# Kernel tuning notes

Hardware: AMD Instinct MI355X
Metric: run time of the kernel (lower is better)

## Reference

```python
import math
import jax, jax.numpy as jnp
from jax import lax
import numpy as np

D_MODEL = 1024
BATCH = 4
SEQ = 4096
DEPTH = 1
DEC_BATCH = 32
DEC_SEQ = 4
PAST_LEN = 8192
PAGE_SIZE = 128

HEAD_DIM = 64
NSA_HEADS = 8
NSA_KV_HEADS = 2
NSA_GROUP = NSA_HEADS // NSA_KV_HEADS
CMP_LEN = 32
CMP_STRIDE = 16
CMP_RATIO = CMP_LEN // CMP_STRIDE
CMP_HIDDEN = 64
SLC_BLOCK = 64
SLC_RATIO = SLC_BLOCK // CMP_STRIDE
N_SELECT = 16
WINDOW = 512
Q_BLOCK = 128
N_KV_SLOTS = 6
GLA_HEADS = 4
GLA_DK = 64
GLA_DV = 128
GLA_LOWRANK = 16
GLA_NORMALIZER = 16.0
GLA_CHUNK = 32
N_BUCKETS = 32
MAX_DISTANCE = 128
D_FF = ((8 * D_MODEL + 767) // 768) * 256
D_PLE = 256
EPS = 1e-6
NEG_INF = -1e30
FORCED_SCORE = 1e9

NSA_Q_DIM = NSA_HEADS * HEAD_DIM
NSA_KV_DIM = N_KV_SLOTS * NSA_KV_HEADS * HEAD_DIM
NSA_GATE_DIM = 3 * NSA_HEADS
GLA_QK_DIM = GLA_HEADS * GLA_DK
GLA_V_DIM = GLA_HEADS * GLA_DV
MIX_WIDTH = NSA_Q_DIM + GLA_V_DIM
IN_SPLITS = (NSA_Q_DIM, NSA_KV_DIM, NSA_GATE_DIM, GLA_QK_DIM, GLA_QK_DIM, GLA_V_DIM, GLA_LOWRANK, GLA_V_DIM)
IN_DIM = sum(IN_SPLITS)


def rmsnorm(x, g):
    xf = x.astype(jnp.float32)
    xf = xf * lax.rsqrt(jnp.mean(xf * xf, axis=-1, keepdims=True) + EPS)
    return xf.astype(x.dtype) * g


def t5_bucket(dist):
    n = jnp.maximum(dist, 0)
    max_exact = N_BUCKETS // 2
    nf = jnp.maximum(n, 1).astype(jnp.float32)
    large = max_exact + (jnp.log(nf / max_exact) / math.log(MAX_DISTANCE / max_exact)
                         * (N_BUCKETS - max_exact)).astype(jnp.int32)
    large = jnp.minimum(large, N_BUCKETS - 1)
    return jnp.where(n < max_exact, n, large)


def split_projection(xn, w_in):
    B, T, _ = xn.shape
    offs = np.cumsum(IN_SPLITS)[:-1].tolist()
    q_n, kv, gt, q_g, k_g, v_g, lr, g_g = jnp.split(xn @ w_in, offs, axis=-1)
    q_n = q_n.reshape(B, T, NSA_KV_HEADS, NSA_GROUP, HEAD_DIM)
    kv = kv.reshape(B, T, N_KV_SLOTS, NSA_KV_HEADS, HEAD_DIM)
    gt = jax.nn.sigmoid(gt).reshape(B, T, 3, NSA_KV_HEADS, NSA_GROUP, 1)
    q_g = q_g.reshape(B, T, GLA_HEADS, GLA_DK) * (GLA_DK ** -0.5)
    k_g = k_g.reshape(B, T, GLA_HEADS, GLA_DK)
    v_g = v_g.reshape(B, T, GLA_HEADS, GLA_DV)
    g_g = g_g.reshape(B, T, GLA_HEADS, GLA_DV)
    return q_n, kv, gt, q_g, k_g, v_g, lr, g_g


def compress_rows(rows, pe, w1, w2):
    B, T, G, HD = rows.shape
    nb = T // CMP_STRIDE
    sub = rows[:, :nb * CMP_STRIDE].reshape(B, nb, CMP_STRIDE, G, HD)
    pe_r = pe.reshape(CMP_RATIO, CMP_STRIDE, HD)
    w1_r = w1.reshape(CMP_RATIO, CMP_STRIDE, HD, CMP_HIDDEN)
    n_cmp = nb - CMP_RATIO + 1
    h = sum(jnp.einsum('bnsgd,sdh->bngh', sub[:, j:j + n_cmp] + pe_r[j][:, None, :], w1_r[j])
            for j in range(CMP_RATIO))
    return jnp.einsum('bngh,hd->bngd', jax.nn.gelu(h), w2)


def nsa_query_block(q, pos, k_cmp, v_cmp, k_slc, v_slc, rel_bias):
    B, Q, G, R, _ = q.shape
    scale = HEAD_DIM ** -0.5
    n_cmp = k_cmp.shape[1]
    n_slc = k_slc.shape[2]
    blk_end = jnp.arange(n_cmp, dtype=jnp.int32) * CMP_STRIDE + (CMP_LEN - 1)
    dist_c = pos[:, None] - blk_end[None, :]
    vis_c = (dist_c >= 0)[None, :, :, None, None]
    bias_c = rel_bias[t5_bucket(dist_c)].reshape(Q, n_cmp, G, R)
    s_c = jnp.einsum('bqgrd,bngd->bqngr', q, k_cmp).astype(jnp.float32) * scale + bias_c
    p_c = jax.nn.softmax(jnp.where(vis_c, s_c, NEG_INF), axis=2) * vis_c
    o_cmp = jnp.einsum('bqngr,bngd->bqgrd', p_c.astype(v_cmp.dtype), v_cmp)
    imp = jnp.swapaxes(p_c.sum(-1), 2, 3)
    lead = CMP_RATIO - 1
    total = SLC_RATIO * n_slc + lead
    imp = jnp.pad(imp, ((0, 0), (0, 0), (0, 0), (lead, total - lead - n_cmp)))
    span = SLC_RATIO * (n_slc - 1) + 1
    imp_slc = sum(imp[..., m - n + lead: m - n + lead + span: SLC_RATIO]
                  for m in range(SLC_RATIO) for n in range(CMP_RATIO))
    blk = jnp.arange(n_slc, dtype=jnp.int32)[None, :]
    cur = (pos // SLC_BLOCK)[:, None]
    vis_s = blk * SLC_BLOCK <= pos[:, None]
    forced = (blk == 0) | (blk == cur) | (blk == cur - 1)
    score = jnp.where(forced[None, :, None], FORCED_SCORE,
                      jnp.where(vis_s[None, :, None], imp_slc, -1.0))
    n_sel = min(N_SELECT, n_slc)
    _, idx = lax.top_k(score, n_sel)
    b_idx = jnp.arange(B)[:, None, None, None]
    g_idx = jnp.arange(G)[None, None, :, None]
    n_keys = n_sel * SLC_BLOCK
    ks = k_slc[b_idx, g_idx, idx].reshape(B, Q, G, n_keys, HEAD_DIM)
    vs = v_slc[b_idx, g_idx, idx].reshape(B, Q, G, n_keys, HEAD_DIM)
    key_pos = (idx[..., None] * SLC_BLOCK + jnp.arange(SLC_BLOCK, dtype=jnp.int32)).reshape(B, Q, G, n_keys)
    dist_s = pos[None, :, None, None] - key_pos
    table_g = rel_bias.reshape(N_BUCKETS, G, R).transpose(1, 0, 2)
    bias_s = table_g[g_idx, t5_bucket(dist_s)]
    s_s = jnp.einsum('bqgrd,bqgkd->bqgkr', q, ks).astype(jnp.float32) * scale + bias_s
    p_s = jax.nn.softmax(jnp.where((dist_s >= 0)[..., None], s_s, NEG_INF), axis=3)
    o_slc = jnp.einsum('bqgkr,bqgkd->bqgrd', p_s.astype(vs.dtype), vs)
    return o_cmp, o_slc


def nsa_global(q, pos, rows, cmp_pe, cmp_w1, cmp_w2, rel_bias, q_block):
    B, T = rows.shape[:2]
    k_cmp = compress_rows(rows[:, :, 0], cmp_pe[0], cmp_w1[0], cmp_w2[0])
    v_cmp = compress_rows(rows[:, :, 1], cmp_pe[1], cmp_w1[1], cmp_w2[1])
    n_slc = -(-T // SLC_BLOCK)
    slc = jnp.pad(rows[:, :, 2:4], ((0, 0), (0, n_slc * SLC_BLOCK - T), (0, 0), (0, 0), (0, 0)))
    slc = slc.reshape(B, n_slc, SLC_BLOCK, 2, NSA_KV_HEADS, HEAD_DIM).transpose(3, 0, 4, 1, 2, 5)
    Q = q.shape[1]
    nqb = Q // q_block
    qb = jnp.swapaxes(q.reshape(B, nqb, q_block, NSA_KV_HEADS, NSA_GROUP, HEAD_DIM), 0, 1)
    pb = pos.reshape(nqb, q_block)
    o_cmp, o_slc = lax.map(
        lambda a: nsa_query_block(a[0], a[1], k_cmp, v_cmp, slc[0], slc[1], rel_bias), (qb, pb))
    o_cmp = jnp.swapaxes(o_cmp, 0, 1).reshape(B, Q, NSA_KV_HEADS, NSA_GROUP, HEAD_DIM)
    o_slc = jnp.swapaxes(o_slc, 0, 1).reshape(B, Q, NSA_KV_HEADS, NSA_GROUP, HEAD_DIM)
    return o_cmp, o_slc


def window_attend(q, k, v, q_pos, k_pos, rel_bias):
    B, N, Q, G, R, _ = q.shape
    K = k.shape[2]
    dist = q_pos[:, :, None] - k_pos[:, None, :]
    valid = ((dist >= 0) & (dist < WINDOW) & (k_pos[:, None, :] >= 0))[None, :, :, :, None, None]
    bias = rel_bias[t5_bucket(dist)].reshape(N, Q, K, G, R)
    s = jnp.einsum('bnqgrd,bnkgd->bnqkgr', q, k).astype(jnp.float32) * (HEAD_DIM ** -0.5) + bias
    p = jax.nn.softmax(jnp.where(valid, s, NEG_INF), axis=3)
    return jnp.einsum('bnqkgr,bnkgd->bnqgrd', p.astype(v.dtype), v)


def gla_chunked(q, k, v, log_a, s0):
    B, T, H, _ = q.shape
    DV = v.shape[-1]
    C = min(GLA_CHUNK, T)
    nc = -(-T // C)
    pad = nc * C - T

    def blocks(a):
        a = jnp.pad(a.astype(jnp.float32), ((0, 0), (0, pad), (0, 0), (0, 0)))
        return jnp.swapaxes(a.reshape(B, nc, C, H, a.shape[-1]), 0, 1)

    causal = jnp.tril(jnp.ones((C, C), dtype=bool))

    def step(S, blk):
        qc, kc, vc, ac = blk
        b = jnp.cumsum(ac, axis=1)
        qe = qc * jnp.exp(b)
        ke = kc * jnp.exp(-b)
        att = jnp.where(causal, jnp.einsum('bihd,bjhd->bhij', qe, ke), 0.0)
        o = jnp.einsum('bhij,bjhv->bihv', att, vc) + jnp.einsum('bihd,bhdv->bihv', qe, S)
        b_last = b[:, -1]
        kd = kc * jnp.exp(b_last[:, None] - b)
        S = S * jnp.exp(b_last)[..., None] + jnp.einsum('bjhd,bjhv->bhdv', kd, vc)
        return S, o

    S, o = lax.scan(step, s0.astype(jnp.float32), (blocks(q), blocks(k), blocks(v), blocks(log_a)))
    o = jnp.swapaxes(o, 0, 1).reshape(B, nc * C, H, DV)[:, :T]
    return o, S


def gla_branch(q_g, k_g, v_g, lr, w_gk, b_gk, s0):
    B, T = q_g.shape[:2]
    log_a = jax.nn.log_sigmoid((lr @ w_gk + b_gk).astype(jnp.float32)) / GLA_NORMALIZER
    o, S = gla_chunked(q_g, k_g, v_g, log_a.reshape(B, T, GLA_HEADS, GLA_DK), s0)
    return o.astype(q_g.dtype), S


def mixer_output(o_cmp, o_slc, o_win, gates, o_gla, g_gla, gla_norm, w_o):
    B, T = o_cmp.shape[:2]
    o_nsa = (gates[:, :, 0] * o_cmp + gates[:, :, 1] * o_slc + gates[:, :, 2] * o_win).reshape(B, T, NSA_Q_DIM)
    o_g = (rmsnorm(o_gla, gla_norm) * jax.nn.silu(g_gla)).reshape(B, T, GLA_V_DIM)
    return jnp.concatenate([o_nsa, o_g], axis=-1) @ w_o


def mix_prompt(xn, w_in, cmp_pe, cmp_w1, cmp_w2, w_gk, b_gk, gla_norm, w_o, rel_bias):
    B, T, _ = xn.shape
    q_n, kv, gates, q_g, k_g, v_g, lr, g_g = split_projection(xn, w_in)
    pos = jnp.arange(T, dtype=jnp.int32)
    o_cmp, o_slc = nsa_global(q_n, pos, kv[:, :, :4], cmp_pe, cmp_w1, cmp_w2, rel_bias, min(Q_BLOCK, T))
    nb = T // Q_BLOCK
    nwb = WINDOW // Q_BLOCK
    wk = jnp.pad(kv[:, :, 4:], ((0, 0), (nwb * Q_BLOCK, 0), (0, 0), (0, 0), (0, 0)))
    wk = wk.reshape(B, nb + nwb, Q_BLOCK, 2, NSA_KV_HEADS, HEAD_DIM)
    band = jnp.concatenate([wk[:, j:j + nb] for j in range(nwb + 1)], axis=2)
    k_pos = (jnp.arange(nb, dtype=jnp.int32)[:, None] - nwb) * Q_BLOCK + jnp.arange((nwb + 1) * Q_BLOCK, dtype=jnp.int32)[None, :]
    o_win = window_attend(q_n.reshape(B, nb, Q_BLOCK, NSA_KV_HEADS, NSA_GROUP, HEAD_DIM),
                          band[:, :, :, 0], band[:, :, :, 1], pos.reshape(nb, Q_BLOCK), k_pos, rel_bias)
    o_win = o_win.reshape(B, T, NSA_KV_HEADS, NSA_GROUP, HEAD_DIM)
    s0 = jnp.zeros((B, GLA_HEADS, GLA_DK, GLA_DV), jnp.float32)
    o_gla, s_new = gla_branch(q_g, k_g, v_g, lr, w_gk, b_gk, s0)
    out = mixer_output(o_cmp, o_slc, o_win, gates, o_gla, g_g, gla_norm, w_o)
# ... rest of the reference not shown
```

## Files before the change

kernel.hip:

```cpp
#include <hip/hip_runtime.h>
#include <cstdio>
#include <cstdint>

constexpr int DM = 1024, TP = 16384, TS = 128, MTOT = TP + TS, MPAD = 16640, SEQ = 4096, NBATCH = 4, DBATCH = 32, DSEQ = 4, PAST = 8192;
constexpr int NPROJ = 3072, DFF = 2816, DPLE = 256, NGU = 2 * DFF;
constexpr int C_QN = 0, C_KV = 512, C_WIN = 1024, C_GT = 1280, C_QG = 1304, C_KG = 1560, C_VG = 1816, C_LR = 2328, C_GG = 2344, NIN = 2856;
constexpr float EPS = 1e-6f;
constexpr size_t O_Y = 0, O_KV = (size_t)MTOT * 1024, O_WINP = O_KV + (size_t)MTOT * 512, O_WINS = O_WINP + 4 * 512 * 256,
                 O_GLAP = O_WINS + (size_t)32 * 512 * 256, O_GLAS = O_GLAP + 4 * 4 * 64 * 128, O_END = O_GLAS + (size_t)32 * 4 * 64 * 128;
namespace pg8 {
#define PG8_LAS __attribute__((address_space(3)))
typedef unsigned short bf16_t;
typedef short bf16x8 __attribute__((ext_vector_type(8)));
typedef float f32x4 __attribute__((ext_vector_type(4)));
typedef unsigned u32x4 __attribute__((ext_vector_type(4)));
constexpr int BM = 256, BK = 64, HALF = 128, HTB = HALF * BK * 2  , STAGE_BYTES = 8 * HTB, NXCD = 8, WGM = 8;

__host__ __device__ __forceinline__ int lds_byte(int r, int c) { const int st = (r >> 4) * 2 + (c >> 5), rr = r & 15, cc = c & 31, ob = rr * 64 + cc * 2; return st * 1024 + (ob ^ (((ob >> 9) & 1) << 5)); }
__host__ __device__ __forceinline__ void stage_rc(int b, int& R, int& C) { const int st = b / 1024, sb = b % 1024, swz = sb ^ (((sb >> 9) & 1) << 5); R = (st >> 1) * 16 + swz / 64; C = (st & 1) * 32 + (swz % 64) / 2; }
__host__ __device__ __forceinline__ int perm32(int rho) { const int n = rho >> 4, i = rho & 15; return 8 * (i >> 2) + 4 * n + (i & 3); }

struct Unit { int pm, pn; };
struct Gemm { const bf16_t* A; const bf16_t* Bt; int M, N, K; };

// ... 921 lines not shown
        for (int dq = 0; dq < 4; ++dq) {
            bf16x8 bf;
            if (SAMPLE) bf = __builtin_bit_cast(bf16x8, pack_f32x8(crow + (size_t)s * 512 + dq * 16));
            else bf = *(const bf16x8*)(prow + (size_t)s * NPROJ + dq * 16);
#pragma unroll
            for (int j = 0; j < 2; ++j)
#pragma unroll
                for (int ht = 0; ht < 2; ++ht) { const bf16x8 af = *(const bf16x8*)(w1p + (size_t)ht * 32 * 2048 + j * 1024 + s * 64 + dq * 16);
                    acc[j][ht] = __builtin_amdgcn_mfma_f32_32x32x16_bf16(af, bf, acc[j][ht], 0, 0, 0); }
        }
    }
    const float* c1p = (const float*)(A.ws + WS_C1) + slot * 64;
    bf16x8 xb[2][2];
#pragma unroll
    for (int ht = 0; ht < 2; ++ht) {
        float xv[16];
#pragma unroll
        for (int r = 0; r < 16; ++r) { const int hid = 32 * ht + (r & 3) + 8 * (r >> 2) + 4 * h;
            const float c1 = c1p[hid];
            const float h1 = __shfl(acc[1][ht][r], (lane & 32) | ((r32 + 1) & 31));
            xv[r] = gelu_tanh(acc[0][ht][r] + h1 + c1); }
#pragma unroll
        for (int s = 0; s < 2; ++s) { v4u pw; pw.x = cvtpk(xv[8 * s], xv[8 * s + 1]); pw.y = cvtpk(xv[8 * s + 2], xv[8 * s + 3]); pw.z = cvtpk(xv[8 * s + 4], xv[8 * s + 5]); pw.w = cvtpk(xv[8 * s + 6], xv[8 * s + 7]); xb[ht][s] = __builtin_bit_cast(bf16x8, pw); }
    }
    const bf16* W2 = (const bf16*)(A.ws + WS_WC2) + (size_t)slot * 64 * 64;
    f32x16 oo[2];
#pragma unroll
    for (int dt = 0; dt < 2; ++dt) {
        oo[dt] = f32x16{};
#pragma unroll
        for (int ht = 0; ht < 2; ++ht)
#pragma unroll
            for (int s = 0; s < 2; ++s) { const bf16* wp = W2 + (size_t)(32 * dt + r32) * 64 + 32 * ht + 16 * s + 4 * h;
                const v2u lo = *(const v2u*)wp, hi = *(const v2u*)(wp + 8); const v4u af = {lo.x, lo.y, hi.x, hi.y};
                oo[dt] = __builtin_amdgcn_mfma_f32_32x32x16_bf16(__builtin_bit_cast(bf16x8, af), xb[ht][s], oo[dt], 0, 0, 0); }
    }
    const int nblk = SAMPLE ? 511 : 255;
    if (r32 < 31 && sb < nblk && sbok) {
        bf16* dst = (bf16*)(A.ws + (SAMPLE ? (slot ? WS_VCS : WS_KCS) : (slot ? WS_VCP : WS_KCP))) + ((size_t)(b * nsb + sb) * 2 + g) * 64;
#pragma unroll
        for (int dt = 0; dt < 2; ++dt)
#pragma unroll
            for (int rq = 0; rq < 4; ++rq) { v2u wv; wv.x = cvtpk(oo[dt][4 * rq], oo[dt][4 * rq + 1]); wv.y = cvtpk(oo[dt][4 * rq + 2], oo[dt][4 * rq + 3]); *(v2u*)(dst + 32 * dt + 8 * rq + 4 * h) = wv; }
    }
}

__device__ __forceinline__ float log_sigmoid(float x) { return fminf(x, 0.f) - __logf(1.0f + __expf(-fabsf(x))); }
constexpr int G_QE = 0, G_KE = 8192, G_KDT = 16384, G_V = 24576, G_ST = 40960, G_LR = 73728, G_SEG = 77824, G_DEC = 79872, G_END = 80128;
__device__ __forceinline__ int sw128(int row, int ch) { return row * 128 + ((ch ^ ((row >> 1) & 7)) << 4); }

__device__ __forceinline__ void gla_local(const Frame& F, const Args& A, LAS unsigned char* sh, int unit) {
    const int b = unit >> 6, hh = (unit >> 4) & 3, sc = unit & 15;
    const int lane = opaque(F.lane), w = F.wave, tid = w * 64 + lane, r32 = lane & 31, h = lane >> 5;
    const bf16* PROJ = (const bf16*)(A.ws + WS_PROJ);
    const size_t tok0 = (size_t)b * SEQ + 256 * sc;
    const int c = lane;
    float wg[16];
#pragma unroll
    for (int r = 0; r < 16; ++r) wg[r] = A.in[13][r * 256 + hh * 64 + c];
    const float bg = A.in[14][hh * 64 + c];
    float Bprev = 0.f;
    const int dvt = w >> 1, it = w & 1;
    f32x16 accS = {};
    const int i16 = lane & 15, tq = i16 >> 2, tp = i16 & 3, g1 = (lane >> 4) & 1;
    const int vcol = ((4 * (dvt ^ tq) + 2 * g1 + (tp >> 1)) << 4) + (tp & 1) * 8;
    __syncthreads();
#pragma unroll 1
    for (int n = 0; n < 4; ++n) {
        const size_t tb = tok0 + 64 * n;
        { const int trow = tid >> 3, pr = tid & 7; const unsigned lw = *(const unsigned*)(PROJ + (tb + trow) * NPROJ + C_LR + 2 * pr);
          LAS float* lr = (LAS float*)(sh + G_LR); lr[trow * 16 + 2 * pr] = bflo(lw); lr[trow * 16 + 2 * pr + 1] = bfhi(lw);
#pragma unroll
          for (int k2 = 0; k2 < 2; ++k2) { const int ch = pr * 2 + k2; const v4u vv = *(const v4u*)(PROJ + (tb + trow) * NPROJ + C_VG + hh * 128 + ch * 8);
              *(LAS v4u*)(sh + G_V + trow * 256 + ((ch ^ ((trow & 3) << 2)) << 4)) = vv; } }
        __syncthreads();
        float cum[8], qv[8], kv[8];
        { LAS const float* lr = (LAS const float*)(sh + G_LR); float run = 0.f;
#pragma unroll
          for (int k = 0; k < 8; ++k) { const int i = 8 * w + k; float x = bg;
#pragma unroll
              for (int r = 0; r < 16; ++r) x += lr[i * 16 + r] * wg[r];
              run += log_sigmoid(x) * (1.0f / 16.0f); cum[k] = run;
              qv[k] = 0.125f * bf2f(PROJ[(tb + i) * NPROJ + C_QG + hh * 64 + c]); kv[k] = bf2f(PROJ[(tb + i) * NPROJ + C_KG + hh * 64 + c]); }
          ((LAS float*)(sh + G_SEG))[w * 64 + c] = run; }
        __syncthreads();
        { LAS const float* seg = (LAS const float*)(sh + G_SEG); float pre = 0.f, tot = 0.f;
#pragma unroll
          for (int g_ = 0; g_ < 8; ++g_) { const float sv = seg[g_ * 64 + c]; tot += sv; if (g_ < w) pre += sv; }
          const float eB = __expf(Bprev);
          unsigned kdw[4];
#pragma unroll
          for (int k = 0; k < 8; ++k) { const int i = 8 * w + k; const float bb = pre + cum[k];
              const float qe = qv[k] * __expf(bb), ke = kv[k] * __expf(-bb), kd = kv[k] * __expf(tot - bb);
              *(LAS unsigned short*)(sh + G_QE + sw128(i, c >> 3) + (c & 7) * 2) = (unsigned short)f2bf(qe);
              *(LAS unsigned short*)(sh + G_KE + sw128(i, c >> 3) + (c & 7) * 2) = (unsigned short)f2bf(ke);
              ((bf16*)(A.ws + WS_QB))[(tb + i) * 256 + hh * 64 + c] = (bf16)f2bf(qe * eB);
              if (k & 1) kdw[k >> 1] |= f2bf(kd) << 16; else kdw[k >> 1] = f2bf(kd); }
          *(LAS v4u*)(sh + G_KDT + sw128(c, w)) = (v4u){kdw[0], kdw[1], kdw[2], kdw[3]};
          if (w == 0) ((LAS float*)(sh + G_DEC))[c] = __expf(tot);
          Bprev += tot; }
        __syncthreads();
        LAS const unsigned char* qeb = sh + G_QE; LAS const unsigned char* keb = sh + G_KE; LAS const unsigned char* vbase = sh + G_V;
        bf16x8 qfr[4];
#pragma unroll
        for (int ks = 0; ks < 4; ++ks) qfr[ks] = *(LAS const bf16x8*)(qeb + sw128(32 * it + r32, 2 * ks + h));
        f32x16 oT = {};
#pragma unroll
        for (int jt = 0; jt < 2; ++jt) {
            if (jt <= it) {
                f32x16 s = {};
#pragma unroll
                for (int ks = 0; ks < 4; ++ks) { const bf16x8 kf = *(LAS const bf16x8*)(keb + sw128(32 * jt + r32, 2 * ks + h)); s = __builtin_amdgcn_mfma_f32_32x32x16_bf16(kf, qfr[ks], s, 0, 0, 0); }
                if (jt == it) {
#pragma unroll
                    for (int r = 0; r < 16; ++r) { const int j = (r & 3) + 8 * (r >> 2) + 4 * h; if (j > r32) s[r] = 0.f; }
                }
#pragma unroll
                for (int s2 = 0; s2 < 2; ++s2) {
                    v4u pw; pw.x = cvtpk(s[8 * s2], s[8 * s2 + 1]); pw.y = cvtpk(s[8 * s2 + 2], s[8 * s2 + 3]); pw.z = cvtpk(s[8 * s2 + 4], s[8 * s2 + 5]); pw.w = cvtpk(s[8 * s2 + 6], s[8 * s2 + 7]);
                    const int row = 32 * jt + 16 * s2 + 4 * h + tq;
                    const s16x4 lo = vtr(vbase + row * 256 + vcol), hi = vtr(vbase + (row + 8) * 256 + vcol);
                    const bf16x8 vf = {lo[0], lo[1], lo[2], lo[3], hi[0], hi[1], hi[2], hi[3]};
                    oT = __builtin_amdgcn_mfma_f32_32x32x16_bf16(vf, __builtin_bit_cast(bf16x8, pw), oT, 0, 0, 0);
                }
            }
        }
        if (n > 0) {
            LAS const unsigned char* stb = sh + G_ST + (n & 1) * 16384;
#pragma unroll
            for (int ks = 0; ks < 4; ++ks) { const bf16x8 sf = *(LAS const bf16x8*)(stb + sw128(32 * dvt + r32, 2 * ks + h)); oT = __builtin_amdgcn_mfma_f32_32x32x16_bf16(sf, qfr[ks], oT, 0, 0, 0); }
        }
        { float* op = (float*)(A.ws + WS_OLOC) + (tb + 32 * it + r32) * 512 + hh * 128 + 32 * dvt + 4 * h;
#pragma unroll
          for (int rq = 0; rq < 4; ++rq) *(f32x4*)(op + 8 * rq) = (f32x4){oT[4 * rq], oT[4 * rq + 1], oT[4 * rq + 2], oT[4 * rq + 3]}; }
        { const float dec = ((LAS const float*)(sh + G_DEC))[32 * it + r32];
#pragma unroll
          for (int r = 0; r < 16; ++r) accS[r] *= dec;
#pragma unroll
          for (int ks = 0; ks < 4; ++ks) {
              const bf16x8 kdf = *(LAS const bf16x8*)(sh + G_KDT + sw128(32 * it + r32, 2 * ks + h));
              const int row = 16 * ks + 8 * h + tq;
              const s16x4 lo = vtr(vbase + row * 256 + vcol), hi = vtr(vbase + (row + 4) * 256 + vcol);
              const bf16x8 vf = {lo[0], lo[1], lo[2], lo[3], hi[0], hi[1], hi[2], hi[3]};
              accS = __builtin_amdgcn_mfma_f32_32x32x16_bf16(vf, kdf, accS, 0, 0, 0);
          }
          LAS unsigned char* stn = sh + G_ST + ((n + 1) & 1) * 16384; const int d = 32 * it + r32;
#pragma unroll
          for (int r = 0; r < 16; ++r) { const int dv = 32 * dvt + (r & 3) + 8 * (r >> 2) + 4 * h; *(LAS unsigned short*)(stn + sw128(dv, d >> 3) + (d & 7) * 2) = (unsigned short)f2bf(accS[r]); } }
        __syncthreads();
    }
    { float* up = (float*)(A.ws + WS_USC) + (size_t)unit * 8192; const int d = 32 * it + r32;
#pragma unroll
      for (int r = 0; r < 16; ++r) { const int dv = 32 * dvt + (r & 3) + 8 * (r >> 2) + 4 * h; up[dv * 64 + d] = accS[r]; }
      if (w == 0) ((float*)(A.ws + WS_DSC))[unit * 64 + c] = __expf(Bprev); }
}

__device__ __forceinline__ void gla_out(const Frame& F, const Args& A, LAS unsigned char* sh, int unit) {
    const int b = unit >> 6, hh = (unit >> 4) & 3, sc = unit & 15;
    const int lane = opaque(F.lane), w = F.wave, tid = w * 64 + lane, r32 = lane & 31, h = lane >> 5;
    const bf16* PROJ = (const bf16*)(A.ws + WS_PROJ);
    const size_t tok0 = (size_t)b * SEQ + 256 * sc;
    const int d4 = (tid & 15) * 4, dvr = tid >> 4;
    f32x4 S[4];
#pragma unroll
    for (int k = 0; k < 4; ++k) S[k] = (f32x4){0.f, 0.f, 0.f, 0.f};
    const float* U0 = (const float*)(A.ws + WS_USC) + (size_t)(unit - sc) * 8192; const float* D0 = (const float*)(A.ws + WS_DSC) + (size_t)(unit - sc) * 64;
#pragma unroll 1
    for (int s = 0; s < sc; ++s) { const f32x4 dd = *(const f32x4*)(D0 + s * 64 + d4);
#pragma unroll
        for (int k = 0; k < 4; ++k) { const f32x4 u = *(const f32x4*)(U0 + (size_t)s * 8192 + (32 * k + dvr) * 64 + d4); S[k] = S[k] * dd + u; } }
    __syncthreads();
#pragma unroll
    for (int k = 0; k < 4; ++k) { const int dv = 32 * k + dvr; v2u wv; wv.x = pk2(S[k].x, S[k].y); wv.y = pk2(S[k].z, S[k].w);
        *(LAS v2u*)(sh + sw128(dv, d4 >> 3) + (d4 & 7) * 2) = wv; }
    if (sc == 15) {
        const f32x4 dd = *(const f32x4*)(D0 + 15 * 64 + d4); float* op = A.out + O_GLAP + (size_t)(b * 4 + hh) * 8192;
#pragma unroll
        for (int k = 0; k < 4; ++k) { const int dv = 32 * k + dvr; const f32x4 u = *(const f32x4*)(U0 + (size_t)15 * 8192 + dv * 64 + d4); const f32x4 e = S[k] * dd + u;
            op[(d4 + 0) * 128 + dv] = e.x; op[(d4 + 1) * 128 + dv] = e.y; op[(d4 + 2) * 128 + dv] = e.z; op[(d4 + 3) * 128 + dv] = e.w; }
    }
    __syncthreads();
    const size_t tok = tok0 + 32 * w + r32;
    f32x16 acc[4];
#pragma unroll
    for (int t = 0; t < 4; ++t) acc[t] = f32x16{};
#pragma unroll
    for (int ks = 0; ks < 4; ++ks) { const bf16x8 qb = *(const bf16x8*)((const bf16*)(A.ws + WS_QB) + tok * 256 + hh * 64 + 16 * ks + 8 * h);
#pragma unroll
        for (int t = 0; t < 4; ++t) { const bf16x8 sf = *(LAS const bf16x8*)(sh + sw128(32 * t + r32, 2 * ks + h)); acc[t] = __builtin_amdgcn_mfma_f32_32x32x16_bf16(sf, qb, acc[t], 0, 0, 0); } }
    const float* ol = (const float*)(A.ws + WS_OLOC) + tok * 512 + hh * 128;
    float ss = 0.f;
#pragma unroll
    for (int t = 0; t < 4; ++t)
#pragma unroll
        for (int rq = 0; rq < 4; ++rq) { const f32x4 v = *(const f32x4*)(ol + 32 * t + 8 * rq + 4 * h);
#pragma unroll
            for (int e = 0; e < 4; ++e) { acc[t][4 * rq + e] += v[e]; ss += acc[t][4 * rq + e] * acc[t][4 * rq + e]; } }
    ss += __shfl_xor(ss, 32);
    const float rstd = 1.0f / sqrtf(ss * (1.0f / 128.0f) + EPS);
    const float* gn = A.in[15]; const bf16* gg = PROJ + tok * NPROJ + C_GG + hh * 128;
    bf16* dst = (bf16*)(A.ws + WS_MIX) + tok * 1024 + 512 + hh * 128;
#pragma unroll
    for (int t = 0; t < 4; ++t)
#pragma unroll
        for (int rq = 0; rq < 4; ++rq) { const int dv0 = 32 * t + 8 * rq + 4 * h; const f32x4 gnv = *(const f32x4*)(gn + dv0); const v2u gw = *(const v2u*)(gg + dv0);
            const float gv[4] = {bflo(gw.x), bfhi(gw.x), bflo(gw.y), bfhi(gw.y)}; float y[4];
#pragma unroll
            for (int e = 0; e < 4; ++e) y[e] = acc[t][4 * rq + e] * rstd * gnv[e] * gv[e] / (1.0f + __expf(-gv[e]));
            v2u ov; ov.x = cvtpk(y[0], y[1]); ov.y = cvtpk(y[2], y[3]); *(v2u*)(dst + dv0) = ov; }
}

__device__ __forceinline__ void gla_sample(const Frame& F, const Args& A, LAS unsigned char* sh, int unit) {
    const int b = unit >> 2, hh = unit & 3, tid = F.wave * 64 + opaque(F.lane);
    const bf16* PROJ = (const bf16*)(A.ws + WS_PROJ);
    LAS float* la = (LAS float*)sh;
    LAS float* qs = la + 256;
    LAS float* ks = qs + 256;
    LAS float* op = ks + 256;
    LAS float* of = op + 2048;
    __syncthreads();
    if (tid < 256) { const int t = tid >> 6, c = tid & 63; const size_t tok = (size_t)TP + b * 4 + t; float x = A.in[14][hh * 64 + c];
#pragma unroll
        for (int r = 0; r < 16; ++r) x += bf2f(PROJ[tok * NPROJ + C_LR + r]) * A.in[13][r * 256 + hh * 64 + c];
        la[tid] = __expf(log_sigmoid(x) * (1.0f / 16.0f)); qs[tid] = 0.125f * bf2f(PROJ[tok * NPROJ + C_QG + hh * 64 + c]); ks[tid] = bf2f(PROJ[tok * NPROJ + C_KG + hh * 64 + c]); }
    __syncthreads();
    const int dv = tid & 127, cg = tid >> 7;
    const float* s0 = A.in[4] + (size_t)(b * 4 + hh) * 8192;
    float S[16];
#pragma unroll
    for (int k = 0; k < 16; ++k) S[k] = s0[(16 * cg + k) * 128 + dv];
#pragma unroll
    for (int t = 0; t < 4; ++t) { const float vv = bf2f(PROJ[((size_t)TP + b * 4 + t) * NPROJ + C_VG + hh * 128 + dv]); float o = 0.f;
#pragma unroll
        for (int k = 0; k < 16; ++k) { const int c = 16 * cg + k; S[k] = la[t * 64 + c] * S[k] + ks[t * 64 + c] * vv; o += qs[t * 64 + c] * S[k]; }
        op[(cg * 4 + t) * 128 + dv] = o; }
    float* so = A.out + O_GLAS + (size_t)(b * 4 + hh) * 8192;
#pragma unroll
    for (int k = 0; k < 16; ++k) so[(16 * cg + k) * 128 + dv] = S[k];
    __syncthreads();
    { const int t = tid >> 7; of[t * 128 + dv] = (op[(0 * 4 + t) * 128 + dv] + op[(1 * 4 + t) * 128 + dv]) + (op[(2 * 4 + t) * 128 + dv] + op[(3 * 4 + t) * 128 + dv]); }
    __syncthreads();
    { const int t = tid >> 7; float ss = 0.f;
      for (int k = 0; k < 128; ++k) { const float v = of[t * 128 + k]; ss += v * v; }
      const float rstd = 1.0f / sqrtf(ss * (1.0f / 128.0f) + EPS); const size_t tok = (size_t)TP + b * 4 + t;
      const float gv = bf2f(PROJ[tok * NPROJ + C_GG + hh * 128 + dv]);
      const float y = of[t * 128 + dv] * rstd * A.in[15][dv] * gv / (1.0f + __expf(-gv));
      ((bf16*)(A.ws + WS_MIX))[tok * 1024 + 512 + hh * 128 + dv] = (bf16)f2bf(y); }
}

#ifdef PROBE_PHASE
#define PREP(k) ((PROBE_PHASE) == (k) ? 2 : 1)
#else
#define PREP(k) 1
#endif
__device__ __forceinline__ void phase2(const Frame& F, const Args& A) {
    LAS unsigned char* sh = F.lds;
    _Pragma("unroll 1") for (int rep = 0; rep < PREP(21); ++rep) { const int gw = F.vcu * NWAVES + F.wave, NGW = F.G * NWAVES; constexpr int NJP = 4 * 2 * 2 * 9, NJS = 32 * 2 * 2 * 17;
      for (int job = gw; job < NJP + NJS; job += NGW) {
          if (job >= NJS) { const int j = job - NJS; const int grp = j % 9, g = (j / 9) & 1, slot = (j / 18) & 1, b = j / 36;
#ifndef SKIP_CMP
 cmp_job<false>(A, b, slot, g, grp, opaque(F.lane));
#endif
 }
          else { const int grp = job % 17, g = (job / 17) & 1, slot = (job / 34) & 1, b = job / 68;
#ifndef SKIP_CMP
 cmp_job<true>(A, b, slot, g, grp, opaque(F.lane));
#endif
 }
      } }
    #ifndef SKIP_GLAL
    _Pragma("unroll 1") for (int rep = 0; rep < PREP(22); ++rep) for (int u = F.vcu; u < 256; u += F.G) gla_local(F, A, sh, u);
#endif
    #ifndef SKIP_GLAS
    _Pragma("unroll 1") for (int rep = 0; rep < PREP(24); ++rep) for (int u = F.vcu; u < 128; u += F.G) gla_sample(F, A, sh, u);
#endif
    __syncthreads();
    attn_fill_lut((LAS float*)(sh + AT_LUT), A.in[24], F.tid);
    __syncthreads();
    _Pragma("unroll 1") for (int rep = 0; rep < PREP(23); ++rep) for (int p = F.vcu; p < 256; p += F.G) { const int bg = p >> 5, s = p & 31;
#ifndef SKIP_WIN
 win_unit(F, A, sh, bg >> 1, bg & 1, 63 - s); win_unit(F, A, sh, bg >> 1, bg & 1, s);
#endif
 }
}
__device__ __forceinline__ void phase3(const Frame& F, const Args& A) {
    LAS unsigned char* sh = F.lds;
    #ifndef SKIP_GLAO
    _Pragma("unroll 1") for (int rep = 0; rep < PREP(31); ++rep) for (int u = F.vcu; u < 256; u += F.G) gla_out(F, A, sh, u);
#endif
    __syncthreads();
    attn_fill_lut((LAS float*)(sh + AT_LUT), A.in[24], F.tid);
    __syncthreads();
    #ifndef SKIP_SAMP
    _Pragma("unroll 1") for (int rep = 0; rep < PREP(32); ++rep) for (int u = F.vcu; u < 64; u += F.G) samp_unit(F, A, sh, u >> 1, u & 1);
#endif
    _Pragma("unroll 1") for (int rep = 0; rep < PREP(33); ++rep) for (int p = F.vcu; p < 256; p += F.G) { const int bg = p >> 5, s = p & 31;
#ifndef SKIP_NSA
 nsa_unit(F, A, sh, bg >> 1, bg & 1, 63 - s); nsa_unit(F, A, sh, bg >> 1, bg & 1, s);
#endif
 }
}

template <class Epi>
__device__ __forceinline__ void skinny_phase(const Frame& F, const bf16* Act, int lda, const bf16* Bt, int K, int njobs, const Epi& E) {
    const int lane = hw_lane(), w = F.wave, c16 = lane & 15, kg = lane >> 4;
    const int tok = TP + 16 * w + c16;
    for (int job = blockIdx.x; job < njobs; job += F.G) {
        const bf16* ap = Bt + (size_t)(16 * job + c16) * K + 8 * kg;
        const bf16* bp = Act + (size_t)tok * lda + 8 * kg;
        f32x4 acc = {0.f, 0.f, 0.f, 0.f};
#pragma unroll 8
        for (int ks = 0; ks < K / 32; ++ks) { const bf16x8 af = *(const bf16x8*)(ap + 32 * ks), bf = *(const bf16x8*)(bp + 32 * ks); acc = __builtin_amdgcn_mfma_f32_16x16x32_bf16(af, bf, acc, 0, 0, 0); }
        E(acc, tok, 16 * job + 4 * kg);
    }
}
struct SkInProj { bf16* proj; float* out;
    __device__ __forceinline__ void operator()(f32x4 v, int tok, int col) const {
        if (col < 512) v = v * 0.125f;
        v2u w; w.x = cvtpk(v[0], v[1]); w.y = cvtpk(v[2], v[3]); *(v2u*)(proj + (size_t)tok * NPROJ + col) = w;
        if (col >= C_KV && col < C_WIN) *(f32x4*)(out + O_KV + (size_t)tok * 512 + (col - C_KV)) = v;
        else if (col >= C_WIN && col < C_GT) { const int rs = tok - TP, b = rs >> 2, i = rs & 3; *(f32x4*)(out + O_WINS + ((size_t)(b * 512 + 508 + i) * 256 + (col - C_WIN))) = v; }
    } };
struct SkResid { const float* base; float* hout; bf16* hb; float* rowss;
    __device__ __forceinline__ void operator()(f32x4 v, int tok, int col) const {
        v = v + *(const f32x4*)(base + (size_t)(tok - TP) * 1024 + col);
        *(f32x4*)(hout + (size_t)tok * 1024 + col) = v;
        v2u w; w.x = cvtpk(v[0], v[1]); w.y = cvtpk(v[2], v[3]); *(v2u*)(hb + (size_t)tok * 1024 + col) = w;
        float ss = (v[0] * v[0] + v[1] * v[1]) + (v[2] * v[2] + v[3] * v[3]); ss += __shfl_xor(ss, 16); ss += __shfl_xor(ss, 32);
        if ((int)(__builtin_amdgcn_mbcnt_hi(~0u, __builtin_amdgcn_mbcnt_lo(~0u, 0u)) >> 4) == 0) atomicAdd(rowss + tok, ss);
    } };
struct SkBf { bf16* O; int ldc;
    __device__ __forceinline__ void operator()(f32x4 v, int tok, int col) const { v2u w; w.x = cvtpk(v[0], v[1]); w.y = cvtpk(v[2], v[3]); *(v2u*)(O + (size_t)tok * ldc + col) = w; } };
struct SkPleGate { const float* h2; const bf16* ple; const float* rowss2; float* y; float* rowss3;
    __device__ __forceinline__ void operator()(f32x4 a, int tok, int col) const {
        const float rstd = __builtin_amdgcn_rsqf(rowss2[tok] * (1.0f / 1024.0f) + EPS);
        const v2u pw = *(const v2u*)(ple + (size_t)tok * 1024 + col); const f32x4 b = *(const f32x4*)(h2 + (size_t)tok * 1024 + col);
        const float pv[4] = {bflo(pw.x), bfhi(pw.x), bflo(pw.y), bfhi(pw.y)}; f32x4 v;
#pragma unroll
        for (int e = 0; e < 4; ++e) v[e] = b[e] + pv[e] * __builtin_amdgcn_rcpf(1.0f + __expf(-a[e] * rstd));
        *(f32x4*)(y + (size_t)tok * 1024 + col) = v;
        float ss = (v[0] * v[0] + v[1] * v[1]) + (v[2] * v[2] + v[3] * v[3]); ss += __shfl_xor(ss, 16); ss += __shfl_xor(ss, 32);
        if ((int)(__builtin_amdgcn_mbcnt_hi(~0u, __builtin_amdgcn_mbcnt_lo(~0u, 0u)) >> 4) == 0) atomicAdd(rowss3 + tok, ss);
    } };

typedef const __attribute__((address_space(4))) Args* ArgsP;
__device__ __forceinline__ Args load_args() {
    Args r{};
#if defined(__HIP_DEVICE_COMPILE__)
    ArgsP p = (ArgsP)__builtin_amdgcn_kernarg_segment_ptr(); asm volatile("" : "+s"(p));
#pragma unroll
    for (int i = 0; i < 26; ++i) r.in[i] = p->in[i];
    r.out = p->out; r.ws = p->ws; r.ph_lo = p->ph_lo; r.ph_hi = p->ph_hi;
#endif
    return r;
}
__global__ void __launch_bounds__(NWAVES * 64, 2) mega_fwd(Args args_unused) {
    extern __shared__ __attribute__((aligned(16))) unsigned char lds_raw[];
    Frame F;
    F.lds = (LAS unsigned char*)lds_raw;
    F.wave = __builtin_amdgcn_readfirstlane((int)threadIdx.x >> 6); F.lane = hw_lane(); F.tid = F.wave * 64 + F.lane;
    F.G = gridDim.x; { const int bx = blockIdx.x; F.vcu = (F.G % 8 == 0) ? (bx % 8) * (F.G / 8) + bx / 8 : bx; }
    int lo, hi; unsigned char* ws;
    { const Args a0 = load_args(); lo = a0.ph_lo; hi = a0.ph_hi; ws = a0.ws; }
    gu32* ctl = (gu32*)(ws + WS_CTL);
    volatile LAS unsigned* MISC = (volatile LAS unsigned*)(F.lds + MISC_OFF);
    for (int u = F.tid; u < (LDS_BYTES - RING_BYTES) / 4; u += NWAVES * 64) ((LAS unsigned*)(F.lds + RING_BYTES))[u] = 0u;
    __syncthreads();
    const bool multi = (hi - lo) > 1;
    XcdBarrier bar; bar.bar = (unsigned*)(ctl + CW_BAR); bar.x = 0; bar.st = nullptr;
    if (multi) bar = xcd_barrier_post((unsigned*)(ctl + CW_BAR), MISC + 8, F.tid);
#define IN(k) (lo <= (k) && (k) < hi)
#ifdef PROBE_PHASE
#define NREP(k) ((PROBE_PHASE) == (k) ? 2 : 1)
#else
#define NREP(k) 1
#endif
    float* dummy_rowss = (float*)(ws + WS_END);
#define SEAM(k) do { if (IN(k) && IN((k) + 1)) { F.lane = hw_lane(); F.tid = F.wave * 64 + F.lane; xcd_barrier(bar, F.tid); } } while (0)
#define REFRESH() do { F.lane = hw_lane(); F.tid = F.wave * 64 + F.lane; } while (0)

    if (IN(0)) { REFRESH(); const Args args = load_args(); _Pragma("unroll 1") for (int rep = 0; rep < NREP(0); ++rep) { __syncthreads(); p0_prologue(F, args); } } SEAM(0);
    if (IN(1)) { REFRESH(); const Args args = load_args(); unsigned char* ws = args.ws;
        pg8::Gemm g{(const pg8::bf16_t*)(ws + WS_XN), (const pg8::bf16_t*)(ws + WS_WIN), TP, NPROJ, 1024}; pg8::StaticOrder S; S.init(TP, NPROJ, F.G, (int)blockIdx.x);
        pg8::EpiInProj E{(pg8::bf16_t*)(ws + WS_PROJ), args.out};
        _Pragma("unroll 1") for (int rep = 0; rep < NREP(1); ++rep) pg8::gemm_phase<pg8::EpiInProj, pg8::StaticOrder, true, true>(F.lds, g, S, E, F.tid);
        skinny_phase(F, (const bf16*)(ws + WS_XN), 1024, (const bf16*)(ws + WS_WIN), 1024, (NIN + 15) / 16, SkInProj{(bf16*)(ws + WS_PROJ), args.out});
    } SEAM(1);
    if (IN(2)) { REFRESH(); const Args args = load_args(); phase2(F, args); } SEAM(2);
    if (IN(3)) { REFRESH(); const Args args = load_args(); phase3(F, args); } SEAM(3);
    if (IN(4)) { REFRESH(); const Args args = load_args(); unsigned char* ws = args.ws; float* rowss1 = (float*)(ws + WS_ROWSS);
        { pg8::Gemm g{(const pg8::bf16_t*)(ws + WS_MIX), (const pg8::bf16_t*)(ws + WS_WO), TP, 1024, 1024}; pg8::StaticOrder S; S.init(TP, 1024, F.G, (int)blockIdx.x);
          _Pragma("unroll 1") for (int rep = 0; rep < NREP(4); ++rep) { pg8::EpiResid E{args.in[0], args.in[1], (float*)(ws + WS_H1), (pg8::bf16_t*)(ws + WS_H1B), rep ? dummy_rowss : rowss1};
          pg8::gemm_phase<pg8::EpiResid, pg8::StaticOrder, true, true>(F.lds, g, S, E, F.tid); } }
        { pg8::Gemm g{(const pg8::bf16_t*)(ws + WS_PPLE), (const pg8::bf16_t*)(ws + WS_WPLE), TP, 1024, 256}; pg8::StaticOrder S; S.init(TP, 1024, F.G, (int)blockIdx.x);
          pg8::EpiBf E{(pg8::bf16_t*)(ws + WS_PLEB), 1024};
          _Pragma("unroll 1") for (int rep = 0; rep < NREP(41); ++rep) pg8::gemm_phase<pg8::EpiBf, pg8::StaticOrder, true, true>(F.lds, g, S, E, F.tid); }
        skinny_phase(F, (const bf16*)(ws + WS_MIX), 1024, (const bf16*)(ws + WS_WO), 1024, 64, SkResid{args.in[1], (float*)(ws + WS_H1), (bf16*)(ws + WS_H1B), rowss1});
        skinny_phase(F, (const bf16*)(ws + WS_PPLE), 256, (const bf16*)(ws + WS_WPLE), 256, 64, SkBf{(bf16*)(ws + WS_PLEB), 1024});
    } SEAM(4);
    if (IN(5)) { REFRESH(); const Args args = load_args(); unsigned char* ws = args.ws; float* rowss1 = (float*)(ws + WS_ROWSS);
        pg8::Gemm g{(const pg8::bf16_t*)(ws + WS_H1B), (const pg8::bf16_t*)(ws + WS_WGU), MPAD, NGU, 1024}; pg8::StaticOrder S; S.init(MPAD, NGU, F.G, (int)blockIdx.x);
        pg8::EpiGateUp E{(pg8::bf16_t*)(ws + WS_ACT), rowss1};
        _Pragma("unroll 1") for (int rep = 0; rep < NREP(5); ++rep) pg8::gemm_phase<pg8::EpiGateUp, pg8::StaticOrder, true, true>(F.lds, g, S, E, F.tid);
    } SEAM(5);
    if (IN(6)) { REFRESH(); const Args args = load_args(); unsigned char* ws = args.ws; float* rowss2 = (float*)(ws + WS_ROWSS) + MPAD;
        pg8::Gemm g{(const pg8::bf16_t*)(ws + WS_ACT), (const pg8::bf16_t*)(ws + WS_WDN), TP, 1024, DFF}; pg8::StaticOrder S; S.init(TP, 1024, F.G, (int)blockIdx.x);
        _Pragma("unroll 1") for (int rep = 0; rep < NREP(6); ++rep) { pg8::EpiResid E{(const float*)(ws + WS_H1), (const float*)(ws + WS_H1) + (size_t)TP * 1024, (float*)(ws + WS_H2), (pg8::bf16_t*)(ws + WS_H2B), rep ? dummy_rowss : rowss2};
        pg8::gemm_phase<pg8::EpiResid, pg8::StaticOrder, true, true>(F.lds, g, S, E, F.tid); }
        skinny_phase(F, (const bf16*)(ws + WS_ACT), DFF, (const bf16*)(ws + WS_WDN), DFF, 64, SkResid{(const float*)(ws + WS_H1) + (size_t)TP * 1024, (float*)(ws + WS_H2), (bf16*)(ws + WS_H2B), rowss2});
    } SEAM(6);
    if (IN(7)) { REFRESH(); const Args args = load_args(); unsigned char* ws = args.ws; float* rowss2 = (float*)(ws + WS_ROWSS) + MPAD; float* rowss3 = rowss2 + MPAD;
        pg8::Gemm g{(const pg8::bf16_t*)(ws + WS_H2B), (const pg8::bf16_t*)(ws + WS_WPG), TP, 1024, 1024}; pg8::StaticOrder S; S.init(TP, 1024, F.G, (int)blockIdx.x);
        _Pragma("unroll 1") for (int rep = 0; rep < NREP(7); ++rep) { pg8::EpiPleGate E{(const float*)(ws + WS_H2), (const pg8::bf16_t*)(ws + WS_PLEB), rowss2, args.out + O_Y, rep ? dummy_rowss : rowss3};
        pg8::gemm_phase<pg8::EpiPleGate, pg8::StaticOrder, true, true>(F.lds, g, S, E, F.tid); }
        skinny_phase(F, (const bf16*)(ws + WS_H2B), 1024, (const bf16*)(ws + WS_WPG), 1024, 64, SkPleGate{(const float*)(ws + WS_H2), (const bf16*)(ws + WS_PLEB), rowss2, args.out + O_Y, rowss3});
    } SEAM(7);
    if (IN(8)) { REFRESH(); const Args args = load_args(); unsigned char* ws = args.ws; float* rowss3 = (float*)(ws + WS_ROWSS) + 2 * MPAD;
        const int gw = F.vcu * NWAVES + F.wave, NGW = F.G * NWAVES; const GAS f32x4* gr = (const GAS f32x4*)args.in[25] + F.lane;
        for (int m = gw; m < MTOT; m += NGW) { GAS f32x4* yr = (GAS f32x4*)(args.out + O_Y + (size_t)m * 1024) + F.lane; const float rstd = 1.0f / sqrtf(rowss3[m] * (1.0f / 1024.0f) + EPS);
#pragma unroll
            for (int j = 0; j < 4; ++j) { const f32x4 v = yr[64 * j], gg = gr[64 * j]; yr[64 * j] = (f32x4){v.x * rstd * gg.x, v.y * rstd * gg.y, v.z * rstd * gg.z, v.w * rstd * gg.w}; } }
    }
#undef IN
#undef SEAM
#undef REFRESH
}

extern "C" void kernel_launch(void* const* d_in, const int* in_sizes, int n_in, void* d_out, int out_size, void* d_ws, size_t ws_size, hipStream_t stream) {
    static int grid = 0;
    if (grid == 0) {
        if (n_in != 26 || (size_t)out_size != O_END || ws_size < WS_END + (1u << 20)) { fprintf(stderr, "kernel_launch: unexpected shapes: n_in %d out %d ws %zu\n", n_in, out_size, ws_size); grid = -1; return; }
        int dev = 0, cus = 0, per_cu = 0;
        if (hipGetDevice(&dev) != hipSuccess || hipDeviceGetAttribute(&cus, hipDeviceAttributeMultiprocessorCount, dev) != hipSuccess) { grid = -1; return; }
        if (hipFuncSetAttribute((const void*)mega_fwd, hipFuncAttributeMaxDynamicSharedMemorySize, LDS_BYTES) != hipSuccess) { fprintf(stderr, "kernel_launch: hipFuncSetAttribute failed\n"); grid = -1; return; }
        if (hipOccupancyMaxActiveBlocksPerMultiprocessor(&per_cu, (const void*)mega_fwd, NWAVES * 64, LDS_BYTES) != hipSuccess || per_cu < 1) { fprintf(stderr, "kernel_launch: occupancy query says %d blocks per CU\n", per_cu); grid = -1; return; }
        (void)hipGetLastError();
        grid = cus;
    }
    if (grid < 0) return;
    (void)hipMemsetAsync((char*)d_ws + WS_CTL, 0, CTL_ZERO_BYTES, stream);
    Args a{};
    for (int i = 0; i < 26; ++i) a.in[i] = (const float*)d_in[i];
    a.out = (float*)d_out; a.ws = (unsigned char*)d_ws;
#ifndef N_LAUNCH_SPLIT
    a.ph_lo = 0; a.ph_hi = 9;
    hipLaunchKernelGGL(mega_fwd, dim3(grid), dim3(NWAVES * 64), LDS_BYTES, stream, a);
#else
    for (int p = 0; p < 9; ++p) { a.ph_lo = p; a.ph_hi = p + 1; hipLaunchKernelGGL(mega_fwd, dim3(grid), dim3(NWAVES * 64), LDS_BYTES, stream, a); }
#endif
}
```

Measured before the change: 1.426 ms.

## Split skinny sample GEMM over K across waves with LDS reduction

The skinny GEMM phase for the 128 sample tokens is restructured so each job covers 32 tokens and one 16-column group. The eight waves split K into four quarters, two waves per quarter, and the partial accumulators are reduced through LDS by the first quarter's waves before the epilogue. This shortens each wave's serial MFMA chain and creates four times as many jobs to fill more blocks. In exchange it adds two block-wide barriers per job and an LDS round trip, and leaves three quarters of the waves idle during the epilogue.

```diff
diff --git a/kernel.hip b/kernel.hip
--- a/kernel.hip
+++ b/kernel.hip
@@ -1247,37 +1247,42 @@
 }
 
 template <class Epi>
-__device__ __forceinline__ void skinny_phase(const Frame& F, const bf16* Act, int lda, const bf16* Bt, int K, int njobs, const Epi& E) {
+__device__ __forceinline__ void skinny_phase(const Frame& F, const bf16* Act, int lda, const bf16* Bt, int K, int ncolgrp, const Epi& E) {
     const int lane = hw_lane(), w = F.wave, c16 = lane & 15, kg = lane >> 4;
-    const int tok = TP + 16 * w + c16;
-    for (int job = blockIdx.x; job < njobs; job += F.G) {
-        const bf16* ap = Bt + (size_t)(16 * job + c16) * K + 8 * kg;
-        const bf16* bp = Act + (size_t)tok * lda + 8 * kg;
+    const int tg = w & 1, kq = w >> 1, kq_len = K / 4;
+    LAS f32x4* xs = (LAS f32x4*)F.lds;
+    for (int job = blockIdx.x; job < 4 * ncolgrp; job += F.G) {
+        const int cg = job >> 2, tok = TP + 32 * (job & 3) + 16 * tg + c16;
+        const bf16* ap = Bt + (size_t)(16 * cg + c16) * K + kq * kq_len + 8 * kg;
+        const bf16* bp = Act + (size_t)tok * lda + kq * kq_len + 8 * kg;
         f32x4 acc = {0.f, 0.f, 0.f, 0.f};
 #pragma unroll 8
-        for (int ks = 0; ks < K / 32; ++ks) { const bf16x8 af = *(const bf16x8*)(ap + 32 * ks), bf = *(const bf16x8*)(bp + 32 * ks); acc = __builtin_amdgcn_mfma_f32_16x16x32_bf16(af, bf, acc, 0, 0, 0); }
-        E(acc, tok, 16 * job + 4 * kg);
+        for (int ks = 0; ks < kq_len / 32; ++ks) { const bf16x8 af = *(const bf16x8*)(ap + 32 * ks), bf = *(const bf16x8*)(bp + 32 * ks); acc = __builtin_amdgcn_mfma_f32_16x16x32_bf16(af, bf, acc, 0, 0, 0); }
+        __syncthreads();
+        xs[w * 64 + lane] = acc;
+        __syncthreads();
+        if (kq == 0) { const f32x4 v = (xs[tg * 64 + lane] + xs[(2 + tg) * 64 + lane]) + (xs[(4 + tg) * 64 + lane] + xs[(6 + tg) * 64 + lane]); E(v, tok, 16 * cg + 4 * kg, kg); }
     }
 }
 struct SkInProj { bf16* proj; float* out;
-    __device__ __forceinline__ void operator()(f32x4 v, int tok, int col) const {
+    __device__ __forceinline__ void operator()(f32x4 v, int tok, int col, int kg) const {
         if (col < 512) v = v * 0.125f;
         v2u w; w.x = cvtpk(v[0], v[1]); w.y = cvtpk(v[2], v[3]); *(v2u*)(proj + (size_t)tok * NPROJ + col) = w;
         if (col >= C_KV && col < C_WIN) *(f32x4*)(out + O_KV + (size_t)tok * 512 + (col - C_KV)) = v;
         else if (col >= C_WIN && col < C_GT) { const int rs = tok - TP, b = rs >> 2, i = rs & 3; *(f32x4*)(out + O_WINS + ((size_t)(b * 512 + 508 + i) * 256 + (col - C_WIN))) = v; }
     } };
 struct SkResid { const float* base; float* hout; bf16* hb; float* rowss;
-    __device__ __forceinline__ void operator()(f32x4 v, int tok, int col) const {
+    __device__ __forceinline__ void operator()(f32x4 v, int tok, int col, int kg) const {
         v = v + *(const f32x4*)(base + (size_t)(tok - TP) * 1024 + col);
         *(f32x4*)(hout + (size_t)tok * 1024 + col) = v;
         v2u w; w.x = cvtpk(v[0], v[1]); w.y = cvtpk(v[2], v[3]); *(v2u*)(hb + (size_t)tok * 1024 + col) = w;
         float ss = (v[0] * v[0] + v[1] * v[1]) + (v[2] * v[2] + v[3] * v[3]); ss += __shfl_xor(ss, 16); ss += __shfl_xor(ss, 32);
-        if ((int)(__builtin_amdgcn_mbcnt_hi(~0u, __builtin_amdgcn_mbcnt_lo(~0u, 0u)) >> 4) == 0) atomicAdd(rowss + tok, ss);
+        if (kg == 0) atomicAdd(rowss + tok, ss);
     } };
 struct SkBf { bf16* O; int ldc;
-    __device__ __forceinline__ void operator()(f32x4 v, int tok, int col) const { v2u w; w.x = cvtpk(v[0], v[1]); w.y = cvtpk(v[2], v[3]); *(v2u*)(O + (size_t)tok * ldc + col) = w; } };
+    __device__ __forceinline__ void operator()(f32x4 v, int tok, int col, int kg) const { v2u w; w.x = cvtpk(v[0], v[1]); w.y = cvtpk(v[2], v[3]); *(v2u*)(O + (size_t)tok * ldc + col) = w; } };
 struct SkPleGate { const float* h2; const bf16* ple; const float* rowss2; float* y; float* rowss3;
-    __device__ __forceinline__ void operator()(f32x4 a, int tok, int col) const {
+    __device__ __forceinline__ void operator()(f32x4 a, int tok, int col, int kg) const {
         const float rstd = __builtin_amdgcn_rsqf(rowss2[tok] * (1.0f / 1024.0f) + EPS);
         const v2u pw = *(const v2u*)(ple + (size_t)tok * 1024 + col); const f32x4 b = *(const f32x4*)(h2 + (size_t)tok * 1024 + col);
         const float pv[4] = {bflo(pw.x), bfhi(pw.x), bflo(pw.y), bfhi(pw.y)}; f32x4 v;
@@ -1285,7 +1290,7 @@
         for (int e = 0; e < 4; ++e) v[e] = b[e] + pv[e] * __builtin_amdgcn_rcpf(1.0f + __expf(-a[e] * rstd));
         *(f32x4*)(y + (size_t)tok * 1024 + col) = v;
         float ss = (v[0] * v[0] + v[1] * v[1]) + (v[2] * v[2] + v[3] * v[3]); ss += __shfl_xor(ss, 16); ss += __shfl_xor(ss, 32);
-        if ((int)(__builtin_amdgcn_mbcnt_hi(~0u, __builtin_amdgcn_mbcnt_lo(~0u, 0u)) >> 4) == 0) atomicAdd(rowss3 + tok, ss);
+        if (kg == 0) atomicAdd(rowss3 + tok, ss);
     } };
 
 typedef const __attribute__((address_space(4))) Args* ArgsP;
```

Result: faster. 1.385 ms (-2.9%).
